# Kernel optimization log

Hardware: AMD Instinct MI355X
Metric: run time of the kernel (lower is better)

## Reference

```python
import math
import jax, jax.numpy as jnp
from jax import lax
import numpy as np

D_MODEL = 1024
BATCH = 8
SEQ = 2048
DEPTH = 2
DEC_BATCH = 32
DEC_SEQ = 4
PAST_LEN = 8192

N_EVEN = (DEPTH + 1) // 2
N_ODD = DEPTH // 2
CONV_CH_A = D_MODEL // 2
CONV_CH_B = D_MODEL // 2
IN_AB = 2 * CONV_CH_A + 3 * CONV_CH_B
KA = 31
KB = 3
KF = 3
HEAD_DIM = 64
N_HEADS = D_MODEL // HEAD_DIM
D_FF = ((8 * D_MODEL // 3 + 255) // 256) * 256
BRANCHES = ((128, 1), (512, 4), (2048, 16))
MAX_WINDOW = 2048
Q_BLOCK = 128
RMS_EPS = 1e-6
LN_EPS = 1e-5


def rms_norm(x, g):
    xf = x.astype(jnp.float32)
    y = xf * lax.rsqrt(jnp.mean(xf * xf, axis=-1, keepdims=True) + RMS_EPS)
    return (y * g.astype(jnp.float32)).astype(x.dtype)


def causal_dwconv(x, state, w):
    k = w.shape[0]
    xp = jnp.concatenate([state.astype(x.dtype), x], axis=1)
    y = lax.conv_general_dilated(xp, w.astype(x.dtype)[:, None, :], (1,), 'VALID',
                                 dimension_numbers=('NWC', 'WIO', 'NWC'),
                                 feature_group_count=x.shape[-1])
    return y, xp[:, xp.shape[1] - (k - 1):]


def conv_mixers(h, st_a, st_b, w_in, wa, ba, lg, lb, wb, w_out):
    z = h @ w_in
    ca, cb = CONV_CH_A, CONV_CH_B
    glu = z[..., :ca] * jax.nn.sigmoid(z[..., ca:2 * ca])
    a, st_a_new = causal_dwconv(glu, st_a, wa)
    af = (a + ba.astype(a.dtype)).astype(jnp.float32)
    mu = jnp.mean(af, axis=-1, keepdims=True)
    var = jnp.mean(jnp.square(af - mu), axis=-1, keepdims=True)
    an = (af - mu) * lax.rsqrt(var + LN_EPS) * lg.astype(jnp.float32) + lb.astype(jnp.float32)
    a_out = (an * jax.nn.sigmoid(an)).astype(h.dtype)
    o = 2 * ca
    gate_b = z[..., o:o + cb]
    gate_c = z[..., o + cb:o + 2 * cb]
    x_t = z[..., o + 2 * cb:o + 3 * cb]
    cbo, st_b_new = causal_dwconv(gate_c * x_t, st_b, wb)
    b_out = gate_b * cbo
    y = jnp.concatenate([a_out, b_out], axis=-1) @ w_out
    return y, st_a_new, st_b_new


def conv_ffn(h, st, w_in, wc, w_down):
    z = h @ w_in
    g, st_new = causal_dwconv(z[..., :D_FF], st, wc)
    return (jax.nn.silu(g) * z[..., D_FF:]) @ w_down, st_new


def alibi_slopes():
    return jnp.asarray(2.0 ** (-8.0 * np.arange(1, N_HEADS + 1) / N_HEADS), dtype=jnp.float32)


def qkv_split(h, w_qkv):
    b, t, _ = h.shape
    z = (h @ w_qkv).reshape(b, t, 3, N_HEADS, HEAD_DIM)
    return z[:, :, 0], z[:, :, 1], z[:, :, 2]


def dilated_branch_prompt(q, k, v, steps, dil, slopes):
    bsz, s_len, nh, hd = q.shape
    sd = s_len // dil
    qb = math.gcd(sd, Q_BLOCK)
    nb = sd // qb
    qf = q.astype(jnp.float32).reshape(bsz, nb, qb, dil, nh, hd)
    pad = ((0, 0), (steps, 0), (0, 0), (0, 0), (0, 0))
    kp = jnp.pad(k.astype(jnp.float32).reshape(bsz, sd, dil, nh, hd), pad)
    vp = jnp.pad(v.astype(jnp.float32).reshape(bsz, sd, dil, nh, hd), pad)
    start = jnp.arange(nb) * qb
    idx = start[:, None] + jnp.arange(qb + steps)[None, :]
    kb = kp[:, idx]
    vb = vp[:, idx]
    s = jnp.einsum('bnirhc,bnjrhc->bnrhij', qf, kb) * (1.0 / math.sqrt(hd))
    ii = jnp.arange(qb)[:, None]
    jj = jnp.arange(qb + steps)[None, :]
    rel = ii + steps - jj
    valid = (rel >= 0) & (rel <= steps) & ((start[:, None, None] + jj - steps) >= 0)[:, :, :]
    bias = -slopes[:, None, None] * (dil * rel).astype(jnp.float32)[None]
    s = jnp.where(valid[None, :, None, None], s + bias, -jnp.inf)
    m = jnp.max(s, axis=-1, keepdims=True)
    p = jnp.exp(s - m)
    l = jnp.sum(p, axis=-1)
    o = jnp.einsum('bnrhij,bnjrhc->bnirhc', p, vb)
    lt = jnp.transpose(l, (0, 1, 4, 2, 3))
    o = (o / lt[..., None]).reshape(bsz, s_len, nh, hd)
    lse = (jnp.transpose(m[..., 0], (0, 1, 4, 2, 3)) + jnp.log(lt)).reshape(bsz, s_len, nh)
    return o, lse


def dilated_branch_sample(q, kc, vc, buf_len, steps, dil, slopes):
    t = q.shape[1]
    hd = q.shape[-1]
    msteps = jnp.arange(steps + 1)
    idx = buf_len + jnp.arange(t)[:, None] - dil * msteps[None, :]
    valid = idx >= 0
    idxc = jnp.maximum(idx, 0)
    kg = kc.astype(jnp.float32)[:, idxc]
    vg = vc.astype(jnp.float32)[:, idxc]
    s = jnp.einsum('bthc,btmhc->bhtm', q.astype(jnp.float32), kg) * (1.0 / math.sqrt(hd))
    s = s - slopes[:, None, None] * (dil * msteps).astype(jnp.float32)[None, None, :]
    s = jnp.where(valid[None, None], s, -jnp.inf)
    m = jnp.max(s, axis=-1, keepdims=True)
    p = jnp.exp(s - m)
    l = jnp.sum(p, axis=-1)
    lt = jnp.transpose(l, (0, 2, 1))
    o = jnp.einsum('bhtm,btmhc->bthc', p, vg) / lt[..., None]
    lse = jnp.transpose(m[..., 0], (0, 2, 1)) + jnp.log(lt)
    return o, lse


def merge_branches(outs, lses):
    w = jax.nn.softmax(jnp.stack(lses, axis=0), axis=0)
    return jnp.sum(w[..., None] * jnp.stack(outs, axis=0), axis=0)


def dilated_attention_prompt(q, k, v, slopes):
    outs, lses = [], []
    for window, dil in BRANCHES:
        o, l = dilated_branch_prompt(q, k, v, window // dil, dil, slopes)
        outs.append(o)
        lses.append(l)
    return merge_branches(outs, lses)


def dilated_attention_sample(q, kc, vc, buf_len, slopes):
    outs, lses = [], []
    for window, dil in BRANCHES:
        o, l = dilated_branch_sample(q, kc, vc, buf_len, window // dil, dil, slopes)
        outs.append(o)
        lses.append(l)
    return merge_branches(outs, lses)


def setup_inputs(seed: int = 0) -> dict:
    key = jax.random.key(seed)
    ks = jax.random.split(key, 24)
    win_len = min(MAX_WINDOW, PAST_LEN)
    f32 = jnp.float32
    nrm = lambda k, shape, scale: jax.random.normal(k, shape, f32) * scale
    return {
        "x_prompt": nrm(ks[0], (BATCH, SEQ, D_MODEL), 1.0),
        "x_sample": nrm(ks[1], (DEC_BATCH, DEC_SEQ, D_MODEL), 1.0),
        "state_conv_a": nrm(ks[2], (N_EVEN, DEC_BATCH, KA - 1, CONV_CH_A), 0.5),
        "state_conv_b": nrm(ks[3], (N_EVEN, DEC_BATCH, KB - 1, CONV_CH_B), 1.0),
        "cache_k": nrm(ks[4], (N_ODD, DEC_BATCH, win_len, N_HEADS, HEAD_DIM), 1.0),
        "cache_v": nrm(ks[5], (N_ODD, DEC_BATCH, win_len, N_HEADS, HEAD_DIM), 1.0),
        "state_ffn": nrm(ks[6], (DEPTH, DEC_BATCH, KF - 1, D_FF), 1.0),
        "g_mix": 1.0 + nrm(ks[7], (DEPTH, D_MODEL), 0.02),
        "g_ffn": 1.0 + nrm(ks[8], (DEPTH, D_MODEL), 0.02),
        "g_final": 1.0 + nrm(ks[9], (D_MODEL,), 0.02),
        "w_in_ab": nrm(ks[10], (N_EVEN, D_MODEL, IN_AB), D_MODEL ** -0.5),
        "conv_a_w": nrm(ks[11], (N_EVEN, KA, CONV_CH_A), KA ** -0.5),
        "conv_a_b": nrm(ks[12], (N_EVEN, CONV_CH_A), 0.02),
        "ln_a_g": 1.0 + nrm(ks[13], (N_EVEN, CONV_CH_A), 0.02),
        "ln_a_b": nrm(ks[14], (N_EVEN, CONV_CH_A), 0.02),
        "conv_b_w": nrm(ks[15], (N_EVEN, KB, CONV_CH_B), KB ** -0.5),
        "w_out_ab": nrm(ks[16], (N_EVEN, CONV_CH_A + CONV_CH_B, D_MODEL), (CONV_CH_A + CONV_CH_B) ** -0.5),
        "w_qkv": nrm(ks[17], (N_ODD, D_MODEL, 3 * N_HEADS * HEAD_DIM), D_MODEL ** -0.5),
        "w_o": nrm(ks[18], (N_ODD, N_HEADS * HEAD_DIM, D_MODEL), (N_HEADS * HEAD_DIM) ** -0.5),
        "w_ffn_in": nrm(ks[19], (DEPTH, D_MODEL, 2 * D_FF), D_MODEL ** -0.5),
        "conv_f_w": nrm(ks[20], (DEPTH, KF, D_FF), KF ** -0.5),
        "w_down": nrm(ks[21], (DEPTH, D_FF, D_MODEL), D_FF ** -0.5),
    }


def reference(x_prompt, x_sample, state_conv_a, state_conv_b, cache_k, cache_v, state_ffn,
              g_mix, g_ffn, g_final, w_in_ab, conv_a_w, conv_a_b, ln_a_g, ln_a_b, conv_b_w, w_out_ab,
              w_qkv, w_o, w_ffn_in, conv_f_w, w_down):
    slopes = alibi_slopes()
    bp, bs = x_prompt.shape[0], x_sample.shape[0]
    buf_len = cache_k.shape[2]
    hp, hs = x_prompt, x_sample
    pa, sa, pb, sb, pk, sk, pv, sv, pf, sf = [], [], [], [], [], [], [], [], [], []
    for layer in range(DEPTH):
        i = layer // 2
        xn_p = rms_norm(hp, g_mix[layer])
        xn_s = rms_norm(hs, g_mix[layer])
        if layer % 2 == 0:
            za = jnp.zeros((bp, KA - 1, CONV_CH_A), hp.dtype)
            zb = jnp.zeros((bp, KB - 1, CONV_CH_B), hp.dtype)
            yp, na, nb_ = conv_mixers(xn_p, za, zb, w_in_ab[i], conv_a_w[i], conv_a_b[i],
                                      ln_a_g[i], ln_a_b[i], conv_b_w[i], w_out_ab[i])
            ys, ma, mb = conv_mixers(xn_s, state_conv_a[i], state_conv_b[i], w_in_ab[i], conv_a_w[i],
                                     conv_a_b[i], ln_a_g[i], ln_a_b[i], conv_b_w[i], w_out_ab[i])
            pa.append(na)
            pb.append(nb_)
            sa.append(ma)
            sb.append(mb)
        else:
            q, k, v = qkv_split(xn_p, w_qkv[i])
            att = dilated_attention_prompt(q, k, v, slopes)
            yp = att.reshape(bp, hp.shape[1], N_HEADS * HEAD_DIM).astype(hp.dtype) @ w_o[i]
            keep = min(MAX_WINDOW, k.shape[1])
            pk.append(k[:, k.shape[1] - keep:])
            pv.append(v[:, v.shape[1] - keep:])
            qs, ks_, vs_ = qkv_split(xn_s, w_qkv[i])
            kc = jnp.concatenate([cache_k[i].astype(ks_.dtype), ks_], axis=1)
            vc = jnp.concatenate([cache_v[i].astype(vs_.dtype), vs_], axis=1)
            att_s = dilated_attention_sample(qs, kc, vc, buf_len, slopes)
            ys = att_s.reshape(bs, hs.shape[1], N_HEADS * HEAD_DIM).astype(hs.dtype) @ w_o[i]
            sk.append(kc[:, kc.shape[1] - buf_len:])
            sv.append(vc[:, vc.shape[1] - buf_len:])
        hp = hp + yp
        hs = hs + ys
        zf = jnp.zeros((bp, KF - 1, D_FF), hp.dtype)
        fp, nfp = conv_ffn(rms_norm(hp, g_ffn[layer]), zf, w_ffn_in[layer], conv_f_w[layer], w_down[layer])
        fs, nfs = conv_ffn(rms_norm(hs, g_ffn[layer]), state_ffn[layer], w_ffn_in[layer], conv_f_w[layer], w_down[layer])
        hp = hp + fp
        hs = hs + fs
        pf.append(nfp)
        sf.append(nfs)
    y_prompt = rms_norm(hp, g_final)
    y_sample = rms_norm(hs, g_final)
    p_conv_a = jnp.stack(pa)
    s_conv_a = jnp.stack(sa)
    p_conv_b = jnp.stack(pb)
    s_conv_b = jnp.stack(sb)
    p_k = jnp.stack(pk)
    s_k = jnp.stack(sk)
    p_v = jnp.stack(pv)
    s_v = jnp.stack(sv)
    p_ffn = jnp.stack(pf)
    s_ffn = jnp.stack(sf)
    return (y_prompt, y_sample, p_conv_a, s_conv_a, p_conv_b, s_conv_b, p_k, s_k, p_v, s_v, p_ffn, s_ffn)
```

## Files before the change

kernel.hip:

```cpp
#include <hip/hip_runtime.h>
#include <hip/hip_cooperative_groups.h>
#include <cstdio>
#include <cstdint>
namespace cg = cooperative_groups;

#define LAS __attribute__((address_space(3)))
typedef unsigned short bf16_t;
typedef short bf16x8 __attribute__((ext_vector_type(8)));
typedef float f32x4 __attribute__((ext_vector_type(4)));
typedef float f32x2 __attribute__((ext_vector_type(2)));
typedef float f32x16 __attribute__((ext_vector_type(16)));
typedef unsigned u32x4 __attribute__((ext_vector_type(4)));
typedef unsigned u32x2 __attribute__((ext_vector_type(2)));
typedef short s16x4 __attribute__((ext_vector_type(4)));

constexpr int D = 1024, SEQ = 2048, NB = 8, MPR = NB * SEQ, NSB = 32, NST = 4, MSA = NSB * NST, MTOT = MPR + MSA, MPAD = 16640;
constexpr int DFF = 2816, NIN = 2560, CH = 512, NH = 16, HD = 64, LBUF = 2048, KA = 31;
constexpr int GAW = 1536;
constexpr float RMS_EPS = 1e-6f, LN_EPS = 1e-5f;
constexpr float LOG2E = 1.4426950408889634f;
constexpr float QSCALE = 0.125f * LOG2E;

constexpr size_t O_YP = 0;
constexpr size_t O_YS = O_YP + (size_t)MPR * D;
// ... 390 lines not shown
    for (int j = 0; j < 4; ++j) { const int n = (lane >> 3) + 8 * j; const LAS float* s = scr + (8 * c) * 33 + n;
        u32x4 o; o.x = cvt_pk_bf16(s[0 * 33], s[1 * 33]); o.y = cvt_pk_bf16(s[2 * 33], s[3 * 33]); o.z = cvt_pk_bf16(s[4 * 33], s[5 * 33]); o.w = cvt_pk_bf16(s[6 * 33], s[7 * 33]);
        *(u32x4*)(WT + (size_t)(np0 + n) * K + k0 + 8 * c) = o; }
    asm volatile("s_waitcnt lgkmcnt(0)" ::: "memory");
}
__device__ __forceinline__ int src_in_ab(int np) {
    const int pn = np >> 8, cc = np & 255, bj = cc >> 7, off = cc & 127;
    if (pn < 4) return (bj ? 512 : 0) + 128 * pn + off;
    if (pn < 8) return (bj ? 2048 : 1536) + 128 * (pn - 4) + off;
    return 1024 + 256 * (pn - 8) + cc;
}
__device__ __forceinline__ int src_ffn(int np) { const int pn = np >> 8, cc = np & 255, bj = cc >> 7, off = cc & 127; return (bj ? DFF : 0) + 128 * pn + off; }

struct Args { const float* in[22]; float* out; unsigned char* ws; };

__device__ __forceinline__ void p0_prologue(const Args& a, LAS unsigned char* lds, int gw, int NGW, int lane, int wave) {
    LAS float* scr = (LAS float*)(lds + wave * 16384);
    unsigned char* ws = a.ws;
    constexpr int I_IN = (D / 64) * (NIN / 32), I_SQ = (D / 64) * (D / 32), I_QKV = (D / 64) * (3 * D / 32), I_F = (D / 64) * (2 * DFF / 32), I_DN = (DFF / 64) * (D / 32);
    constexpr int NITEMS = I_IN + 2 * I_SQ + I_QKV + 2 * I_F + 2 * I_DN;
    for (int it = gw; it < NITEMS; it += NGW) {
        int r = it;
        if (r < I_IN) { const int nb = NIN / 32, kb = r / nb, n0 = 32 * (r % nb); transpose_item(a.in[10], D, NIN, (bf16_t*)(ws + WS_WIN), 64 * kb, n0, src_in_ab(n0), a.in[7], scr, lane); continue; } r -= I_IN;
        if (r < I_SQ) { const int nb = D / 32, kb = r / nb, n0 = 32 * (r % nb); transpose_item(a.in[16], D, D, (bf16_t*)(ws + WS_WOUT), 64 * kb, n0, n0, nullptr, scr, lane); continue; } r -= I_SQ;
        if (r < I_QKV) { const int nb = 3 * D / 32, kb = r / nb, n0 = 32 * (r % nb); transpose_item(a.in[17], D, 3 * D, (bf16_t*)(ws + WS_WQKV), 64 * kb, n0, n0, a.in[7] + D, scr, lane); continue; } r -= I_QKV;
        if (r < I_SQ) { const int nb = D / 32, kb = r / nb, n0 = 32 * (r % nb); transpose_item(a.in[18], D, D, (bf16_t*)(ws + WS_WO), 64 * kb, n0, n0, nullptr, scr, lane); continue; } r -= I_SQ;
        if (r < 2 * I_F) { const int l = r / I_F; r -= l * I_F; const int nb = 2 * DFF / 32, kb = r / nb, n0 = 32 * (r % nb);
            transpose_item(a.in[19] + (size_t)l * D * 2 * DFF, D, 2 * DFF, (bf16_t*)(ws + (l ? WS_WF1 : WS_WF0)), 64 * kb, n0, src_ffn(n0), a.in[8] + l * D, scr, lane); continue; } r -= 2 * I_F;
        { const int l = r / I_DN; r -= l * I_DN; const int nb = D / 32, kb = r / nb, n0 = 32 * (r % nb);
            transpose_item(a.in[21] + (size_t)l * DFF * D, DFF, D, (bf16_t*)(ws + (l ? WS_WD1 : WS_WD0)), 64 * kb, n0, n0, nullptr, scr, lane); }
// ... 12 lines not shown
#pragma unroll
        for (int h = 0; h < 2; ++h) { const int r = r0 + h * NGW; if (r >= MPAD) continue;
#pragma unroll
            for (int j = 0; j < 4; ++j) sq[h] += (v[h][j].x * v[h][j].x + v[h][j].y * v[h][j].y) + (v[h][j].z * v[h][j].z + v[h][j].w * v[h][j].w);
            const float s = wave_sum(sq[h]);
            u32x2* o8 = (u32x2*)(HB + (size_t)r * D) + lane;
#pragma unroll
            for (int j = 0; j < 4; ++j) { u32x2 w; w.x = cvt_pk_bf16(v[h][j].x, v[h][j].y); w.y = cvt_pk_bf16(v[h][j].z, v[h][j].w); o8[64 * j] = w; }
            if (r < MPR) { if (lane < 16) ssq[(size_t)r * 64 + lane] = (lane == 0) ? s : 0.f; } else ssq[(size_t)r * 64 + lane] = (lane == 0) ? s : 0.f; }
    }
    {
        const int tot = NSB * 26 * (CH / 4);
        for (int i = gw * 64 + lane; i < tot; i += NGW * 64) { const int sb = i / (26 * (CH / 4)), rem = i % (26 * (CH / 4));
            ((f32x4*)(a.out + O_SCA + (size_t)sb * 30 * CH))[rem] = ((const f32x4*)(a.in[2] + (size_t)sb * 30 * CH + 4 * CH))[rem]; }
    }
    {
        const size_t per = (size_t)(LBUF - NST) * D / 4;
        const size_t tot = per * NSB, stride = (size_t)NGW * 64;
        for (size_t i0 = (size_t)gw * 64 + lane; i0 < tot; i0 += 4 * stride) {
            f32x4 kv[4], vv[4];
#pragma unroll
            for (int u = 0; u < 4; ++u) { const size_t i = i0 + u * stride; if (i < tot) { const size_t sb = i / per, rem = i % per;
                kv[u] = __builtin_nontemporal_load((const f32x4*)(a.in[4] + (sb * LBUF + NST) * D) + rem); vv[u] = __builtin_nontemporal_load((const f32x4*)(a.in[5] + (sb * LBUF + NST) * D) + rem); } }
#pragma unroll
            for (int u = 0; u < 4; ++u) { const size_t i = i0 + u * stride; if (i < tot) { const size_t sb = i / per, rem = i % per;
                __builtin_nontemporal_store(kv[u], (f32x4*)(a.out + O_SK + sb * LBUF * D) + rem); __builtin_nontemporal_store(vv[u], (f32x4*)(a.out + O_SV + sb * LBUF * D) + rem); } }
        }
    }
}

__device__ __forceinline__ void p2_conv(const Args& a, LAS unsigned char* lds, int tid, int lane, int wave) {
    unsigned char* ws = a.ws;
    const bf16_t* GA = (const bf16_t*)(ws + WS_GA); bf16_t* AB = (bf16_t*)(ws + WS_AB);
    LAS float* T = (LAS float*)lds;
    for (int u = blockIdx.x; u < 512 + NSB; u += gridDim.x) {
        const float* wa = a.in[11]; const float* ba = a.in[12]; const float* lg = a.in[13]; const float* lb = a.in[14]; const float* wb = a.in[15];
        asm volatile("" : "+s"(wa), "+s"(ba), "+s"(lg), "+s"(lb), "+s"(wb));
        const bool samp = u >= 512; const int sb = u - 512;
        const int row0 = samp ? MPR + sb * NST : u * 32, nrows = samp ? NST : 32;
        const int t0 = samp ? 0 : (row0 & (SEQ - 1));
        const int nvec = (nrows + 30) * (CH / 8);
        {
            u32x4 wv[8];
// ... 148 lines not shown
                float up[8] = {bflo(uv.x), bfhi(uv.x), bflo(uv.y), bfhi(uv.y), bflo(uv.z), bfhi(uv.z), bflo(uv.w), bfhi(uv.w)};
                float o[8];
#pragma unroll
                for (int e = 0; e < 8; ++e) { const float y = w0[e] * gm2[e] + w1[e] * gm1[e] + w2[e] * g[e]; o[e] = y * sigmoidf_(y) * up[e]; gm2[e] = gm1[e]; gm1[e] = g[e]; }
                u32x4 w4; w4.x = cvt_pk_bf16(o[0], o[1]); w4.y = cvt_pk_bf16(o[2], o[3]); w4.z = cvt_pk_bf16(o[4], o[5]); w4.w = cvt_pk_bf16(o[6], o[7]);
                *(u32x4*)(U + off) = w4;
            }
        }
    }
}

constexpr int AT_OACC = 0, AT_OSTR = 65, AT_ML = 256 * AT_OSTR * 4, AT_STG = AT_ML + 2048, AT_KSTR = 144, AT_WSTG = 32 * AT_KSTR + 4096, AT_PSC = 0;
static_assert(AT_STG + NWAVES * AT_WSTG <= MISC_OFF && NWAVES * 2048 <= AT_ML, "attention LDS");
__device__ __forceinline__ int crow(int r, int hi) { return (r & 3) + 8 * (r >> 2) + 4 * hi; }

__device__ __forceinline__ void attn_task(const bf16_t* Qh, const bf16_t* Kh, const bf16_t* Vh, int dil, int cls, int s0, int nq, float slope2, int qlbase, int qlstep, bool first,
                                          LAS unsigned char* lds, int wave, int lane) {
    const int r32 = lane & 31, hi = lane >> 5;
    const int qi = r32 < nq ? r32 : nq - 1;
    const bf16_t* qp = Qh + (size_t)(cls + dil * (s0 + qi)) * D + hi * 8;
    bf16x8 qr[4];
#pragma unroll
    for (int d0 = 0; d0 < 4; ++d0) qr[d0] = *(const bf16x8*)(qp + d0 * 16);
    float m_run = -INFINITY, l_run = 0.f; f32x16 o[2]; o[0] = f32x16{}; o[1] = f32x16{};
    LAS unsigned char* kst = lds + AT_STG + wave * AT_WSTG; LAS unsigned char* vst = kst + 32 * AT_KSTR;
    const float sdil = slope2 * (float)dil;
    f32x16 cb;
#pragma unroll
    for (int r = 0; r < 16; ++r) cb[r] = -sdil * (float)(r32 - 4 * hi + 128 - ((r & 3) + 8 * (r >> 2)));
    const int i_first = s0 < 128 ? (128 - s0) >> 5 : 0;
    const int vb = ((lane >> 4) & 1) * 32 + (lane & 3) * 8 + (4 * hi + ((lane & 15) >> 2)) * 64;
#pragma clang loop unroll(disable)
    for (int i = 4; i >= i_first; --i) {
        const int kb = s0 - 128 + 32 * i;
        u32x4 kk[4], vv[4];
#pragma unroll
        for (int j = 0; j < 4; ++j) { const int kv = (lane >> 3) + 8 * j; const int sv = kb + kv < 0 ? 0 : kb + kv; const size_t ro = (size_t)(cls + dil * sv) * D + (lane & 7) * 8;
            kk[j] = *(const u32x4*)(Kh + ro); vv[j] = *(const u32x4*)(Vh + ro); }
#pragma unroll
        for (int j = 0; j < 4; ++j) { const int kv = (lane >> 3) + 8 * j; *(LAS u32x4*)(kst + kv * AT_KSTR + (lane & 7) * 16) = kk[j]; }
        asm volatile("s_waitcnt lgkmcnt(0)" ::: "memory");
        bf16x8 kf[4];
#pragma unroll
        for (int d0 = 0; d0 < 4; ++d0) kf[d0] = *(const LAS bf16x8*)(kst + r32 * AT_KSTR + d0 * 32 + hi * 16);
        const float toff = sdil * (float)(32 * i);
        f32x16 st;
#pragma unroll
        for (int r = 0; r < 16; ++r) st[r] = cb[r] + toff;
#pragma unroll
        for (int d0 = 0; d0 < 4; ++d0) st = __builtin_amdgcn_mfma_f32_32x32x16_bf16(kf[d0], qr[d0], st, 0, 0, 0);
        asm volatile("" ::: "memory");
#pragma unroll
        for (int j = 0; j < 4; ++j) { const int kv = (lane >> 3) + 8 * j, part = lane & 7;
            *(LAS u32x4*)(vst + (part >> 2) * 2048 + (kv >> 3) * 512 + (kv & 7) * 64 + (part & 3) * 16) = vv[j]; }
        if (i == 0 || i == 4 || kb < 0) {
            int cmin = (i == 0) ? r32 : 0; cmin = cmin > -kb ? cmin : -kb; const int cmax = (i == 4) ? r32 : 31;
            const int lo_ = cmin - 4 * hi, hi_ = cmax - 4 * hi;
#pragma unroll
            for (int r = 0; r < 16; ++r) { const int c = (r & 3) + 8 * (r >> 2); st[r] = (c >= lo_ && c <= hi_) ? st[r] : -INFINITY; }
        }
        float mx = fmaxf(fmaxf(st[0], st[1]), fmaxf(st[2], st[3]));
#pragma unroll
        for (int r = 4; r < 16; r += 4) mx = fmaxf(mx, fmaxf(fmaxf(st[r], st[r + 1]), fmaxf(st[r + 2], st[r + 3])));
        { auto rr = __builtin_amdgcn_permlane32_swap(__float_as_uint(mx), __float_as_uint(mx), false, false); mx = fmaxf(__uint_as_float(rr[0]), __uint_as_float(rr[1])); }
        if (__any(mx > m_run)) {
            const float m_new = fmaxf(m_run, mx);
            const float alpha = __builtin_amdgcn_exp2f(m_run - ((m_new == -INFINITY) ? 0.f : m_new));
            l_run *= alpha; m_run = m_new;
#pragma unroll
            for (int r = 0; r < 16; ++r) { o[0][r] *= alpha; o[1][r] *= alpha; }
        }
        const float m_use = (m_run == -INFINITY) ? 0.f : m_run;
        float ps = 0.f;
#pragma unroll
        for (int r = 0; r < 16; ++r) { const float p = __builtin_amdgcn_exp2f(st[r] - m_use); st[r] = p; ps += p; }
        l_run += ps;
        bf16x8 pa[2];
#pragma unroll
        for (int s = 0; s < 2; ++s) { u32x4 w; w.x = cvt_pk_bf16(st[8 * s + 0], st[8 * s + 1]); w.y = cvt_pk_bf16(st[8 * s + 2], st[8 * s + 3]); w.z = cvt_pk_bf16(st[8 * s + 4], st[8 * s + 5]); w.w = cvt_pk_bf16(st[8 * s + 6], st[8 * s + 7]);
            pa[s] = __builtin_bit_cast(bf16x8, w); }
        asm volatile("s_waitcnt lgkmcnt(0)" ::: "memory");
#pragma unroll
        for (int d0 = 0; d0 < 2; ++d0)
#pragma unroll
            for (int s = 0; s < 2; ++s) {
                const s16x4 lo = __builtin_bit_cast(s16x4, __builtin_amdgcn_ds_read_tr16_b64_v4i16((LAS s16x4*)(vst + vb + d0 * 2048 + s * 1024)));
                const s16x4 hh = __builtin_bit_cast(s16x4, __builtin_amdgcn_ds_read_tr16_b64_v4i16((LAS s16x4*)(vst + vb + d0 * 2048 + s * 1024 + 512)));
                const bf16x8 vf = (bf16x8){lo[0], lo[1], lo[2], lo[3], hh[0], hh[1], hh[2], hh[3]};
                o[d0] = __builtin_amdgcn_mfma_f32_32x32x16_bf16(vf, pa[s], o[d0], 0, 0, 0);
            }
        asm volatile("s_waitcnt lgkmcnt(0)" ::: "memory");
    }
    { auto rr = __builtin_amdgcn_permlane32_swap(__float_as_uint(l_run), __float_as_uint(l_run), false, false); l_run = __uint_as_float(rr[0]) + __uint_as_float(rr[1]); }
    if (r32 < nq) {
        const int ql = qlbase + qlstep * r32;
        LAS float* oa = (LAS float*)(lds + AT_OACC) + ql * AT_OSTR;
        LAS float* ml = (LAS float*)(lds + AT_ML) + ql * 2;
        float a_old = 0.f, a_new = 1.f, m_new = m_run, l_new = l_run;
        if (!first) { const float m_old = ml[0], l_old = ml[1]; m_new = fmaxf(m_old, m_run); const float mu = (m_new == -INFINITY) ? 0.f : m_new;
            a_old = __builtin_amdgcn_exp2f(m_old - mu); a_new = __builtin_amdgcn_exp2f(m_run - mu); l_new = l_old * a_old + l_run * a_new; }
#pragma unroll
        for (int d0 = 0; d0 < 2; ++d0)
#pragma unroll
            for (int r = 0; r < 16; ++r) { const int d = 32 * d0 + crow(r, hi); float v = o[d0][r] * a_new; if (!first) v += oa[d] * a_old; oa[d] = v; }
        asm volatile("s_waitcnt lgkmcnt(0)" ::: "memory");
        if (hi == 0) { ml[0] = m_new; ml[1] = l_new; }
    }
}

__device__ __forceinline__ void p8_attention(const Args& a, LAS unsigned char* lds, int tid, int lane, int wave, int mode) {
    unsigned char* ws = a.ws;
    const bf16_t* Q = (const bf16_t*)(ws + WS_Q); const bf16_t* K = (const bf16_t*)(ws + WS_K); const bf16_t* V = (const bf16_t*)(ws + WS_V); bf16_t* O = (bf16_t*)(ws + WS_AB);
    if (mode & 1) {
        const float* QS = (const float*)(ws + WS_QS);
        LAS float* psc = (LAS float*)(lds + AT_PSC + wave * 2048);
        for (int task = blockIdx.x * NWAVES + wave; task < NSB * NH * NST; task += gridDim.x * NWAVES) {
            const int sb = task / (NH * NST), h = (task / NST) % NH, j = task % NST;
            const float slope2 = exp2f(-0.5f * (float)(h + 1)) * LOG2E;
            const float* kc = a.in[4] + (size_t)sb * LBUF * D + h * HD; const float* vc = a.in[5] + (size_t)sb * LBUF * D + h * HD;
// ... 40 lines not shown
            if (lane < 16) { u32x2 w; w.x = cvt_pk_bf16(acc4[0] * il, acc4[1] * il); w.y = cvt_pk_bf16(acc4[2] * il, acc4[3] * il);
                *(u32x2*)(O + (size_t)(MPR + sb * NST + j) * D + h * HD + 4 * dc) = w; }
            asm volatile("s_waitcnt lgkmcnt(0)" ::: "memory");
        }
    }
    __syncthreads();
    if (mode & 2) {
    const int nun = NB * NH * 8, per_round = gridDim.x;
    for (int u0 = blockIdx.x; u0 < nun; u0 += per_round) {
        int u = u0;
        if ((gridDim.x & 7) == 0 && nun % (int)gridDim.x == 0) { const int x = blockIdx.x & 7, slot = blockIdx.x >> 3, spx = gridDim.x >> 3, rnd = u0 / per_round, j = rnd * spx + slot; u = x * (nun >> 3) + j;
            const int sq = u & 7, r4 = rnd & 3, qb = (r4 == 0) ? sq : (r4 == 1) ? 7 - sq : (r4 == 2) ? ((sq + 4) & 7) : ((3 - sq) & 7); u = (u & ~7) | qb; }
        const int qblk = u & 7, h = (u >> 3) & 15, b = u >> 7;
        const float slope2 = exp2f(-0.5f * (float)(h + 1)) * LOG2E;
        const bf16_t* Qh = Q + (size_t)b * SEQ * D + h * HD; const bf16_t* Kh = K + (size_t)b * SEQ * D + h * HD; const bf16_t* Vh = V + (size_t)b * SEQ * D + h * HD;
#pragma clang loop unroll(disable)
        for (int tk = 0; tk < 4; ++tk) {
            int dil, cls, s0, nq, qlb, qls;
            if (tk == 0) { dil = 1; cls = 0; s0 = 256 * qblk + 32 * wave; nq = 32; qlb = 32 * wave; qls = 1; }
            else if (tk == 1) { dil = 4; cls = wave & 3; s0 = 64 * qblk + 32 * (wave >> 2); nq = 32; qlb = (wave & 3) + 128 * (wave >> 2); qls = 4; }
            else { dil = 16; cls = 2 * wave + (tk - 2); s0 = 16 * qblk; nq = 16; qlb = cls; qls = 16; }
            attn_task(Qh, Kh, Vh, dil, cls, s0, nq, slope2, qlb, qls, tk == 0, lds, wave, lane);
            if (tk != 2) __syncthreads();
        }
        {
            const int ql = tid >> 1, dh = (tid & 1) * 32;
            const LAS float* oa = (const LAS float*)(lds + AT_OACC) + ql * AT_OSTR + dh;
            const float inv = __builtin_amdgcn_rcpf(((const LAS float*)(lds + AT_ML))[ql * 2 + 1]);
            bf16_t* op = O + (size_t)(b * SEQ + 256 * qblk + ql) * D + h * HD + dh;
#pragma unroll
            for (int e = 0; e < 4; ++e) { u32x4 w; w.x = cvt_pk_bf16(oa[8 * e + 0] * inv, oa[8 * e + 1] * inv); w.y = cvt_pk_bf16(oa[8 * e + 2] * inv, oa[8 * e + 3] * inv);
                w.z = cvt_pk_bf16(oa[8 * e + 4] * inv, oa[8 * e + 5] * inv); w.w = cvt_pk_bf16(oa[8 * e + 6] * inv, oa[8 * e + 7] * inv); *(u32x4*)(op + 8 * e) = w; }
        }
        __syncthreads();
    }
    }
}

// ... 158 lines not shown
#define REP_P5 1
#define REP_P6 1
#define PROBE_SKIP_EPI 0
#define REP_P7 1
#define REP_P8 1
#define REP_P8S 1
#define REP_P13 1
#define REPEAT(n) for (int rep_ = 0; rep_ < (n); ++rep_)

    for (int rep_all = 0; rep_all < REP_ALL; ++rep_all) {
    if (rep_all) { GRID_BAR(); }
    REPEAT(REP_P0) { PH(0) { PHASE_BEGIN p0_prologue(a, lds, gw, NGW, lane, wave); } if (rep_ + 1 < REP_P0) { GRID_BAR(); } }
    GRID_BAR();
    REPEAT(REP_P1) { if (rep_) { GRID_BAR(); } PH(1) {
        PHASE_BEGIN
        pg8::Gemm g{(const bf16_t*)(ws + WS_HB), (const bf16_t*)(ws + WS_WIN), MPAD, NIN, D}; pg8::StaticOrder S; S.init(MPAD, NIN, G, (int)blockIdx.x);
        pg8::EpiInAB E{(bf16_t*)(ws + WS_GA), (const float*)(ws + WS_SSQ), a.out};
        pg8::gemm_phase<pg8::EpiInAB, pg8::StaticOrder, true, true>(lds, g, S, E);
    } }
    GRID_BAR();
    REPEAT(REP_P2) { if (rep_) { GRID_BAR(); } PH(2) { PHASE_BEGIN p2_conv(a, lds, tid, lane, wave); } }
    GRID_BAR();
    REPEAT(REP_P3) { if (rep_) { GRID_BAR(); } PH(3) {
        PHASE_BEGIN
        pg8::Gemm g{(const bf16_t*)(ws + WS_AB), (const bf16_t*)(ws + WS_WOUT), MPR, D, D}; pg8::StaticOrder S; S.init(MPR, D, G, (int)blockIdx.x);
        pg8::EpiResid E{(bf16_t*)(ws + WS_HB), (float*)(ws + WS_SSQ), 0};
        pg8::gemm_phase<pg8::EpiResid, pg8::StaticOrder, true, true>(lds, g, S, E);
        sample_gemm<0, D>(lds, (const bf16_t*)(ws + WS_AB) + (size_t)MPR * D, (const bf16_t*)(ws + WS_WOUT), D, nullptr, nullptr, (bf16_t*)(ws + WS_HB) + (size_t)MPR * D,
                          (float*)(ws + WS_SSQ), nullptr, nullptr, nullptr, tid, lane, wave);
    } }
    GRID_BAR();
#pragma clang loop unroll(disable)
    for (int layer = 0; layer < 2; ++layer) {
// ... 10 lines not shown
            REPEAT(REP_P8S) { PH(8) { PHASE_BEGIN p8_attention(a, lds, tid, lane, wave, 1); } }
            REPEAT(REP_P8) { if (rep_) { GRID_BAR(); } PH(8) { PHASE_BEGIN p8_attention(a, lds, tid, lane, wave, 2); } }
            GRID_BAR();
            PH(9) {
                PHASE_BEGIN
                pg8::Gemm g{(const bf16_t*)(ws + WS_AB), (const bf16_t*)(ws + WS_WO), MPR, D, D}; pg8::StaticOrder S; S.init(MPR, D, G, (int)blockIdx.x);
                pg8::EpiResid E{(bf16_t*)(ws + WS_HB), (float*)(ws + WS_SSQ), 0};
                pg8::gemm_phase<pg8::EpiResid, pg8::StaticOrder, true, true>(lds, g, S, E);
                sample_gemm<0, D>(lds, (const bf16_t*)(ws + WS_AB) + (size_t)MPR * D, (const bf16_t*)(ws + WS_WO), D, nullptr, nullptr, (bf16_t*)(ws + WS_HB) + (size_t)MPR * D,
                                  (float*)(ws + WS_SSQ), nullptr, nullptr, nullptr, tid, lane, wave);
            }
            GRID_BAR();
        }
        REPEAT(REP_P4) { if (rep_) { GRID_BAR(); } PH(4) {
            PHASE_BEGIN
            pg8::Gemm g{(const bf16_t*)(ws + WS_HB), (const bf16_t*)(ws + (layer ? WS_WF1 : WS_WF0)), MPAD, 2 * DFF, D}; pg8::StaticOrder S; S.init(MPAD, 2 * DFF, G, (int)blockIdx.x);
            pg8::EpiFfn E{(bf16_t*)(ws + WS_ZG), (bf16_t*)(ws + WS_ZU), (bf16_t*)(ws + WS_U), (float*)(ws + WS_SG), (float*)(ws + WS_SU), a.in[20] + (size_t)layer * 3 * DFF, (const float*)(ws + WS_SSQ), a.out, layer};
            pg8::gemm_phase<pg8::EpiFfn, pg8::StaticOrder, true, true>(lds, g, S, E);
        } }
        GRID_BAR();
        REPEAT(REP_P5) { if (rep_) { GRID_BAR(); } PH(5) { PHASE_BEGIN p5_fix(a, layer, blockIdx.x * NTHREADS + tid, G * NTHREADS); } }
        GRID_BAR();
        REPEAT(REP_P6) { if (rep_) { GRID_BAR(); } PH(6) {
            PHASE_BEGIN
            pg8::Gemm g{(const bf16_t*)(ws + WS_U), (const bf16_t*)(ws + (layer ? WS_WD1 : WS_WD0)), MPR, D, DFF}; pg8::StaticOrder S; S.init(MPR, D, G, (int)blockIdx.x);
            const bool real_ = (rep_ + 1 == REP_P6);
            pg8::EpiResid E{(bf16_t*)(ws + WS_HB), real_ ? (float*)(ws + WS_SSQ) : (float*)(ws + WS_ZU), real_ ? 0 : 1};
            pg8::gemm_phase<pg8::EpiResid, pg8::StaticOrder, true, true>(lds, g, S, E);
            if (real_) sample_gemm<0, DFF>(lds, (const bf16_t*)(ws + WS_U) + (size_t)MPR * DFF, (const bf16_t*)(ws + (layer ? WS_WD1 : WS_WD0)), D, nullptr, nullptr, (bf16_t*)(ws + WS_HB) + (size_t)MPR * D,
                                (float*)(ws + WS_SSQ), nullptr, nullptr, nullptr, tid, lane, wave);
        } }
        GRID_BAR();
    }
// ... 24 lines not shown
```

Baseline: 1.477 ms.

## Overlap KV cache copy with GEMM phases and pair attention branch tasks

Splits the large sample KV-cache copy so that only part of it runs in the prologue. The remaining chunks run on a few spare blocks during the input-projection and FFN GEMM phases, which are given fewer blocks (224/240 of 256). Separately, the attention kernel now processes two branch tasks interleaved in one loop (attn_task2) with a split merge step, giving more independent MFMA work and fewer syncs. The trade-off is fewer blocks for the GEMMs and higher register pressure in attention.

Measured after the change: 1.441 ms, median of 2. 1.03x faster.

```diff
diff --git a/kernel.hip b/kernel.hip
--- a/kernel.hip
+++ b/kernel.hip
@@ -428,6 +428,23 @@
 
 struct Args { const float* in[22]; float* out; unsigned char* ws; };
 
+__device__ __forceinline__ void copy_range(const Args& a, size_t lo, size_t hi, int bi, int nb, int tid) {
+    const size_t per = (size_t)(LBUF - NST) * D / 4;
+    const size_t stride = (size_t)nb * NTHREADS;
+    for (size_t i0 = lo + (size_t)bi * NTHREADS + tid; i0 < hi; i0 += 8 * stride) {
+        f32x4 kv[8], vv[8];
+#pragma unroll
+        for (int u = 0; u < 8; ++u) { const size_t i = i0 + u * stride; if (i < hi) { const size_t sb = i / per, rem = i % per;
+            kv[u] = __builtin_nontemporal_load((const f32x4*)(a.in[4] + (sb * LBUF + NST) * D) + rem); vv[u] = __builtin_nontemporal_load((const f32x4*)(a.in[5] + (sb * LBUF + NST) * D) + rem); } }
+#pragma unroll
+        for (int u = 0; u < 8; ++u) { const size_t i = i0 + u * stride; if (i < hi) { const size_t sb = i / per, rem = i % per;
+            __builtin_nontemporal_store(kv[u], (f32x4*)(a.out + O_SK + sb * LBUF * D) + rem); __builtin_nontemporal_store(vv[u], (f32x4*)(a.out + O_SV + sb * LBUF * D) + rem); } }
+    }
+}
+constexpr int FR_P1 = 5, FR_P4 = 5, FR_P10 = 5, GE_P1 = 224, GE_FF = 240;
+constexpr size_t CP_TOT = (size_t)(LBUF - NST) * D / 4 * NSB;
+constexpr size_t CP_C0 = CP_TOT * (64 - FR_P1 - FR_P4 - FR_P10) / 64, CP_C1 = CP_C0 + CP_TOT * FR_P1 / 64, CP_C2 = CP_C1 + CP_TOT * FR_P4 / 64;
+
 __device__ __forceinline__ void p0_prologue(const Args& a, LAS unsigned char* lds, int gw, int NGW, int lane, int wave) {
     LAS float* scr = (LAS float*)(lds + wave * 16384);
     unsigned char* ws = a.ws;
@@ -470,19 +487,7 @@
         for (int i = gw * 64 + lane; i < tot; i += NGW * 64) { const int sb = i / (26 * (CH / 4)), rem = i % (26 * (CH / 4));
             ((f32x4*)(a.out + O_SCA + (size_t)sb * 30 * CH))[rem] = ((const f32x4*)(a.in[2] + (size_t)sb * 30 * CH + 4 * CH))[rem]; }
     }
-    {
-        const size_t per = (size_t)(LBUF - NST) * D / 4;
-        const size_t tot = per * NSB, stride = (size_t)NGW * 64;
-        for (size_t i0 = (size_t)gw * 64 + lane; i0 < tot; i0 += 4 * stride) {
-            f32x4 kv[4], vv[4];
-#pragma unroll
-            for (int u = 0; u < 4; ++u) { const size_t i = i0 + u * stride; if (i < tot) { const size_t sb = i / per, rem = i % per;
-                kv[u] = __builtin_nontemporal_load((const f32x4*)(a.in[4] + (sb * LBUF + NST) * D) + rem); vv[u] = __builtin_nontemporal_load((const f32x4*)(a.in[5] + (sb * LBUF + NST) * D) + rem); } }
-#pragma unroll
-            for (int u = 0; u < 4; ++u) { const size_t i = i0 + u * stride; if (i < tot) { const size_t sb = i / per, rem = i % per;
-                __builtin_nontemporal_store(kv[u], (f32x4*)(a.out + O_SK + sb * LBUF * D) + rem); __builtin_nontemporal_store(vv[u], (f32x4*)(a.out + O_SV + sb * LBUF * D) + rem); } }
-        }
-    }
+    copy_range(a, 0, CP_C0, blockIdx.x, gridDim.x, threadIdx.x);
 }
 
 __device__ __forceinline__ void p2_conv(const Args& a, LAS unsigned char* lds, int tid, int lane, int wave) {
@@ -661,95 +666,128 @@
 static_assert(AT_STG + NWAVES * AT_WSTG <= MISC_OFF && NWAVES * 2048 <= AT_ML, "attention LDS");
 __device__ __forceinline__ int crow(int r, int hi) { return (r & 3) + 8 * (r >> 2) + 4 * hi; }
 
-__device__ __forceinline__ void attn_task(const bf16_t* Qh, const bf16_t* Kh, const bf16_t* Vh, int dil, int cls, int s0, int nq, float slope2, int qlbase, int qlstep, bool first,
-                                          LAS unsigned char* lds, int wave, int lane) {
+struct AttnRes { f32x16 o0, o1; float m, l; };
+#define AT_KLOAD(X, kk_, vv_) _Pragma("unroll") for (int j = 0; j < 4; ++j) { const int kv_ = (lane >> 3) + 8 * j; const int sv_ = kb##X + kv_ < 0 ? 0 : kb##X + kv_; \
+        const size_t ro_ = (size_t)(cls##X + dil##X * sv_) * D + (lane & 7) * 8; kk_[j] = *(const u32x4*)(Kh + ro_); vv_[j] = *(const u32x4*)(Vh + ro_); }
+#define AT_CB() asm volatile("" ::: "memory")
+__device__ __forceinline__ void attn_task2(const bf16_t* Qh, const bf16_t* Kh, const bf16_t* Vh, float slope2,
+                                           int dilA, int clsA, int s0A, int nqA, int dilB, int clsB, int s0B, int nqB,
+                                           LAS unsigned char* lds, int wave, int lane, AttnRes& RA, AttnRes& RB) {
+    asm volatile("" : "+v"(lane));
     const int r32 = lane & 31, hi = lane >> 5;
-    const int qi = r32 < nq ? r32 : nq - 1;
-    const bf16_t* qp = Qh + (size_t)(cls + dil * (s0 + qi)) * D + hi * 8;
-    bf16x8 qr[4];
-#pragma unroll
-    for (int d0 = 0; d0 < 4; ++d0) qr[d0] = *(const bf16x8*)(qp + d0 * 16);
-    float m_run = -INFINITY, l_run = 0.f; f32x16 o[2]; o[0] = f32x16{}; o[1] = f32x16{};
+    const int qa_ = r32 < nqA ? r32 : nqA - 1, qb_ = r32 < nqB ? r32 : nqB - 1;
+    const bf16_t* qpA = Qh + (size_t)(clsA + dilA * (s0A + qa_)) * D + hi * 8; const bf16_t* qpB = Qh + (size_t)(clsB + dilB * (s0B + qb_)) * D + hi * 8;
+    bf16x8 qrA[4], qrB[4];
+#pragma unroll
+    for (int d0 = 0; d0 < 4; ++d0) { qrA[d0] = *(const bf16x8*)(qpA + d0 * 16); qrB[d0] = *(const bf16x8*)(qpB + d0 * 16); }
+    float mA = -INFINITY, lA = 0.f, mB = -INFINITY, lB = 0.f;
+    f32x16 oA0 = f32x16{}, oA1 = f32x16{}, oB0 = f32x16{}, oB1 = f32x16{};
     LAS unsigned char* kst = lds + AT_STG + wave * AT_WSTG; LAS unsigned char* vst = kst + 32 * AT_KSTR;
-    const float sdil = slope2 * (float)dil;
-    f32x16 cb;
-#pragma unroll
-    for (int r = 0; r < 16; ++r) cb[r] = -sdil * (float)(r32 - 4 * hi + 128 - ((r & 3) + 8 * (r >> 2)));
-    const int i_first = s0 < 128 ? (128 - s0) >> 5 : 0;
+    const float sdA = slope2 * (float)dilA, sdB = slope2 * (float)dilB;
+    const float lbase = (float)(r32 - 4 * hi + 128);
+    const int ifA = s0A < 128 ? (128 - s0A) >> 5 : 0, ifB = s0B < 128 ? (128 - s0B) >> 5 : 0, imin = ifA < ifB ? ifA : ifB;
     const int vb = ((lane >> 4) & 1) * 32 + (lane & 3) * 8 + (4 * hi + ((lane & 15) >> 2)) * 64;
 #pragma clang loop unroll(disable)
-    for (int i = 4; i >= i_first; --i) {
-        const int kb = s0 - 128 + 32 * i;
-        u32x4 kk[4], vv[4];
-#pragma unroll
-        for (int j = 0; j < 4; ++j) { const int kv = (lane >> 3) + 8 * j; const int sv = kb + kv < 0 ? 0 : kb + kv; const size_t ro = (size_t)(cls + dil * sv) * D + (lane & 7) * 8;
-            kk[j] = *(const u32x4*)(Kh + ro); vv[j] = *(const u32x4*)(Vh + ro); }
-#pragma unroll
-        for (int j = 0; j < 4; ++j) { const int kv = (lane >> 3) + 8 * j; *(LAS u32x4*)(kst + kv * AT_KSTR + (lane & 7) * 16) = kk[j]; }
-        asm volatile("s_waitcnt lgkmcnt(0)" ::: "memory");
-        bf16x8 kf[4];
-#pragma unroll
-        for (int d0 = 0; d0 < 4; ++d0) kf[d0] = *(const LAS bf16x8*)(kst + r32 * AT_KSTR + d0 * 32 + hi * 16);
-        const float toff = sdil * (float)(32 * i);
-        f32x16 st;
-#pragma unroll
-        for (int r = 0; r < 16; ++r) st[r] = cb[r] + toff;
-#pragma unroll
-        for (int d0 = 0; d0 < 4; ++d0) st = __builtin_amdgcn_mfma_f32_32x32x16_bf16(kf[d0], qr[d0], st, 0, 0, 0);
-        asm volatile("" ::: "memory");
-#pragma unroll
-        for (int j = 0; j < 4; ++j) { const int kv = (lane >> 3) + 8 * j, part = lane & 7;
-            *(LAS u32x4*)(vst + (part >> 2) * 2048 + (kv >> 3) * 512 + (kv & 7) * 64 + (part & 3) * 16) = vv[j]; }
-        if (i == 0 || i == 4 || kb < 0) {
-            int cmin = (i == 0) ? r32 : 0; cmin = cmin > -kb ? cmin : -kb; const int cmax = (i == 4) ? r32 : 31;
-            const int lo_ = cmin - 4 * hi, hi_ = cmax - 4 * hi;
-#pragma unroll
-            for (int r = 0; r < 16; ++r) { const int c = (r & 3) + 8 * (r >> 2); st[r] = (c >= lo_ && c <= hi_) ? st[r] : -INFINITY; }
-        }
-        float mx = fmaxf(fmaxf(st[0], st[1]), fmaxf(st[2], st[3]));
-#pragma unroll
-        for (int r = 4; r < 16; r += 4) mx = fmaxf(mx, fmaxf(fmaxf(st[r], st[r + 1]), fmaxf(st[r + 2], st[r + 3])));
-        { auto rr = __builtin_amdgcn_permlane32_swap(__float_as_uint(mx), __float_as_uint(mx), false, false); mx = fmaxf(__uint_as_float(rr[0]), __uint_as_float(rr[1])); }
-        if (__any(mx > m_run)) {
-            const float m_new = fmaxf(m_run, mx);
-            const float alpha = __builtin_amdgcn_exp2f(m_run - ((m_new == -INFINITY) ? 0.f : m_new));
-            l_run *= alpha; m_run = m_new;
-#pragma unroll
-            for (int r = 0; r < 16; ++r) { o[0][r] *= alpha; o[1][r] *= alpha; }
-        }
-        const float m_use = (m_run == -INFINITY) ? 0.f : m_run;
-        float ps = 0.f;
-#pragma unroll
-        for (int r = 0; r < 16; ++r) { const float p = __builtin_amdgcn_exp2f(st[r] - m_use); st[r] = p; ps += p; }
-        l_run += ps;
-        bf16x8 pa[2];
-#pragma unroll
-        for (int s = 0; s < 2; ++s) { u32x4 w; w.x = cvt_pk_bf16(st[8 * s + 0], st[8 * s + 1]); w.y = cvt_pk_bf16(st[8 * s + 2], st[8 * s + 3]); w.z = cvt_pk_bf16(st[8 * s + 4], st[8 * s + 5]); w.w = cvt_pk_bf16(st[8 * s + 6], st[8 * s + 7]);
-            pa[s] = __builtin_bit_cast(bf16x8, w); }
-        asm volatile("s_waitcnt lgkmcnt(0)" ::: "memory");
-#pragma unroll
-        for (int d0 = 0; d0 < 2; ++d0)
-#pragma unroll
-            for (int s = 0; s < 2; ++s) {
-                const s16x4 lo = __builtin_bit_cast(s16x4, __builtin_amdgcn_ds_read_tr16_b64_v4i16((LAS s16x4*)(vst + vb + d0 * 2048 + s * 1024)));
-                const s16x4 hh = __builtin_bit_cast(s16x4, __builtin_amdgcn_ds_read_tr16_b64_v4i16((LAS s16x4*)(vst + vb + d0 * 2048 + s * 1024 + 512)));
-                const bf16x8 vf = (bf16x8){lo[0], lo[1], lo[2], lo[3], hh[0], hh[1], hh[2], hh[3]};
-                o[d0] = __builtin_amdgcn_mfma_f32_32x32x16_bf16(vf, pa[s], o[d0], 0, 0, 0);
-            }
-        asm volatile("s_waitcnt lgkmcnt(0)" ::: "memory");
-    }
-    { auto rr = __builtin_amdgcn_permlane32_swap(__float_as_uint(l_run), __float_as_uint(l_run), false, false); l_run = __uint_as_float(rr[0]) + __uint_as_float(rr[1]); }
+    for (int i = 4; i >= imin; --i) {
+        const int kbA = s0A - 128 + 32 * i, kbB = s0B - 128 + 32 * i;
+        u32x4 kkA[4], vvA[4], kkB[4], vvB[4];
+        AT_KLOAD(A, kkA, vvA)
+        AT_KLOAD(B, kkB, vvB)
+        bf16x8 kfA[4], kfB[4]; s16x4 tlA[4], thA[4];
+#pragma unroll
+        for (int j = 0; j < 4; ++j) *(LAS u32x4*)(kst + ((lane >> 3) + 8 * j) * AT_KSTR + (lane & 7) * 16) = kkA[j];
+        AT_CB();
+#pragma unroll
+        for (int d0 = 0; d0 < 4; ++d0) kfA[d0] = *(const LAS bf16x8*)(kst + r32 * AT_KSTR + d0 * 32 + hi * 16);
+        AT_CB();
+#pragma unroll
+        for (int j = 0; j < 4; ++j) *(LAS u32x4*)(kst + ((lane >> 3) + 8 * j) * AT_KSTR + (lane & 7) * 16) = kkB[j];
+        AT_CB();
+#pragma unroll
+        for (int d0 = 0; d0 < 4; ++d0) kfB[d0] = *(const LAS bf16x8*)(kst + r32 * AT_KSTR + d0 * 32 + hi * 16);
+        AT_CB();
+#pragma unroll
+        for (int j = 0; j < 4; ++j) { const int kv = (lane >> 3) + 8 * j, part = lane & 7; const int off_ = (part >> 2) * 2048 + (kv >> 3) * 512 + (kv & 7) * 64 + (part & 3) * 16;
+            *(LAS u32x4*)(kst + off_) = vvA[j]; *(LAS u32x4*)(vst + off_) = vvB[j]; }
+        AT_CB();
+#pragma unroll
+        for (int q = 0; q < 4; ++q) { tlA[q] = __builtin_bit_cast(s16x4, __builtin_amdgcn_ds_read_tr16_b64_v4i16((LAS s16x4*)(kst + vb + (q >> 1) * 2048 + (q & 1) * 1024)));
+                                      thA[q] = __builtin_bit_cast(s16x4, __builtin_amdgcn_ds_read_tr16_b64_v4i16((LAS s16x4*)(kst + vb + (q >> 1) * 2048 + (q & 1) * 1024 + 512))); }
+        AT_CB();
+        f32x16 stA, stB;
+        { const float tA = sdA * ((float)(32 * i) - lbase), tB = sdB * ((float)(32 * i) - lbase);
+#pragma unroll
+          for (int r = 0; r < 16; ++r) { const float c_r = (float)((r & 3) + 8 * (r >> 2)); stA[r] = tA + sdA * c_r; stB[r] = tB + sdB * c_r; } }
+#pragma unroll
+        for (int d0 = 0; d0 < 4; ++d0) { stA = __builtin_amdgcn_mfma_f32_32x32x16_bf16(kfA[d0], qrA[d0], stA, 0, 0, 0); stB = __builtin_amdgcn_mfma_f32_32x32x16_bf16(kfB[d0], qrB[d0], stB, 0, 0, 0); }
+        if (i == 0 || i == 4 || kbA < 0 || kbB < 0) {
+            int cminA = (i == 0) ? r32 : 0; cminA = cminA > -kbA ? cminA : -kbA; int cminB = (i == 0) ? r32 : 0; cminB = cminB > -kbB ? cminB : -kbB;
+            const int cmax = (i == 4) ? r32 : 31;
+            const int loA = cminA - 4 * hi, loB = cminB - 4 * hi, hi_ = cmax - 4 * hi;
+#pragma unroll
+            for (int r = 0; r < 16; ++r) { const int c = (r & 3) + 8 * (r >> 2); stA[r] = (c >= loA && c <= hi_) ? stA[r] : -INFINITY; stB[r] = (c >= loB && c <= hi_) ? stB[r] : -INFINITY; }
+        }
+        float mxA = fmaxf(fmaxf(stA[0], stA[1]), fmaxf(stA[2], stA[3])), mxB = fmaxf(fmaxf(stB[0], stB[1]), fmaxf(stB[2], stB[3]));
+#pragma unroll
+        for (int r = 4; r < 16; r += 4) { mxA = fmaxf(mxA, fmaxf(fmaxf(stA[r], stA[r + 1]), fmaxf(stA[r + 2], stA[r + 3]))); mxB = fmaxf(mxB, fmaxf(fmaxf(stB[r], stB[r + 1]), fmaxf(stB[r + 2], stB[r + 3]))); }
+        { auto ra = __builtin_amdgcn_permlane32_swap(__float_as_uint(mxA), __float_as_uint(mxA), false, false); mxA = fmaxf(__uint_as_float(ra[0]), __uint_as_float(ra[1]));
+          auto rb = __builtin_amdgcn_permlane32_swap(__float_as_uint(mxB), __float_as_uint(mxB), false, false); mxB = fmaxf(__uint_as_float(rb[0]), __uint_as_float(rb[1])); }
+        if (__any((mxA > mA) || (mxB > mB))) {
+            const float nA = fmaxf(mA, mxA), nB = fmaxf(mB, mxB);
+            const float alA = __builtin_amdgcn_exp2f(mA - ((nA == -INFINITY) ? 0.f : nA)), alB = __builtin_amdgcn_exp2f(mB - ((nB == -INFINITY) ? 0.f : nB));
+            const float fA = (nA == mA) ? 1.0f : alA, fB = (nB == mB) ? 1.0f : alB;
+            lA *= fA; lB *= fB; mA = nA; mB = nB;
+#pragma unroll
+            for (int r = 0; r < 16; ++r) { oA0[r] *= fA; oA1[r] *= fA; oB0[r] *= fB; oB1[r] *= fB; }
+        }
+        const float muA = (mA == -INFINITY) ? 0.f : mA, muB = (mB == -INFINITY) ? 0.f : mB;
+        float psA = 0.f, psB = 0.f;
+#pragma unroll
+        for (int r = 0; r < 16; ++r) { const float pA = __builtin_amdgcn_exp2f(stA[r] - muA), pB = __builtin_amdgcn_exp2f(stB[r] - muB); stA[r] = pA; stB[r] = pB; psA += pA; psB += pB; }
+        lA += psA; lB += psB;
+        bf16x8 paA[2], paB[2];
+#pragma unroll
+        for (int s_ = 0; s_ < 2; ++s_) {
+            u32x4 w; w.x = cvt_pk_bf16(stA[8 * s_ + 0], stA[8 * s_ + 1]); w.y = cvt_pk_bf16(stA[8 * s_ + 2], stA[8 * s_ + 3]); w.z = cvt_pk_bf16(stA[8 * s_ + 4], stA[8 * s_ + 5]); w.w = cvt_pk_bf16(stA[8 * s_ + 6], stA[8 * s_ + 7]);
+            paA[s_] = __builtin_bit_cast(bf16x8, w);
+            w.x = cvt_pk_bf16(stB[8 * s_ + 0], stB[8 * s_ + 1]); w.y = cvt_pk_bf16(stB[8 * s_ + 2], stB[8 * s_ + 3]); w.z = cvt_pk_bf16(stB[8 * s_ + 4], stB[8 * s_ + 5]); w.w = cvt_pk_bf16(stB[8 * s_ + 6], stB[8 * s_ + 7]);
+            paB[s_] = __builtin_bit_cast(bf16x8, w); }
+#pragma unroll
+        for (int s_ = 0; s_ < 2; ++s_) {
+            { const int q = s_; const bf16x8 vf = (bf16x8){tlA[q][0], tlA[q][1], tlA[q][2], tlA[q][3], thA[q][0], thA[q][1], thA[q][2], thA[q][3]}; oA0 = __builtin_amdgcn_mfma_f32_32x32x16_bf16(vf, paA[s_], oA0, 0, 0, 0); }
+            { const int q = 2 + s_; const bf16x8 vf = (bf16x8){tlA[q][0], tlA[q][1], tlA[q][2], tlA[q][3], thA[q][0], thA[q][1], thA[q][2], thA[q][3]}; oA1 = __builtin_amdgcn_mfma_f32_32x32x16_bf16(vf, paA[s_], oA1, 0, 0, 0); }
+        }
+        AT_CB();
+        s16x4 tlB[4], thB[4];
+#pragma unroll
+        for (int q = 0; q < 4; ++q) { tlB[q] = __builtin_bit_cast(s16x4, __builtin_amdgcn_ds_read_tr16_b64_v4i16((LAS s16x4*)(vst + vb + (q >> 1) * 2048 + (q & 1) * 1024)));
+                                      thB[q] = __builtin_bit_cast(s16x4, __builtin_amdgcn_ds_read_tr16_b64_v4i16((LAS s16x4*)(vst + vb + (q >> 1) * 2048 + (q & 1) * 1024 + 512))); }
+        AT_CB();
+#pragma unroll
+        for (int s_ = 0; s_ < 2; ++s_) {
+            { const int q = s_; const bf16x8 vf = (bf16x8){tlB[q][0], tlB[q][1], tlB[q][2], tlB[q][3], thB[q][0], thB[q][1], thB[q][2], thB[q][3]}; oB0 = __builtin_amdgcn_mfma_f32_32x32x16_bf16(vf, paB[s_], oB0, 0, 0, 0); }
+            { const int q = 2 + s_; const bf16x8 vf = (bf16x8){tlB[q][0], tlB[q][1], tlB[q][2], tlB[q][3], thB[q][0], thB[q][1], thB[q][2], thB[q][3]}; oB1 = __builtin_amdgcn_mfma_f32_32x32x16_bf16(vf, paB[s_], oB1, 0, 0, 0); }
+        }
+        AT_CB();
+    }
+    { auto ra = __builtin_amdgcn_permlane32_swap(__float_as_uint(lA), __float_as_uint(lA), false, false); lA = __uint_as_float(ra[0]) + __uint_as_float(ra[1]);
+      auto rb = __builtin_amdgcn_permlane32_swap(__float_as_uint(lB), __float_as_uint(lB), false, false); lB = __uint_as_float(rb[0]) + __uint_as_float(rb[1]); }
+    RA.o0 = oA0; RA.o1 = oA1; RA.m = mA; RA.l = lA; RB.o0 = oB0; RB.o1 = oB1; RB.m = mB; RB.l = lB;
+}
+#undef AT_KLOAD
+#undef AT_CB
+__device__ __forceinline__ void attn_merge(const AttnRes& R, int nq, int qlbase, int qlstep, bool first, LAS unsigned char* lds, int lane) {
+    asm volatile("" : "+v"(lane));
+    const int r32 = lane & 31, hi = lane >> 5;
     if (r32 < nq) {
         const int ql = qlbase + qlstep * r32;
         LAS float* oa = (LAS float*)(lds + AT_OACC) + ql * AT_OSTR;
         LAS float* ml = (LAS float*)(lds + AT_ML) + ql * 2;
-        float a_old = 0.f, a_new = 1.f, m_new = m_run, l_new = l_run;
-        if (!first) { const float m_old = ml[0], l_old = ml[1]; m_new = fmaxf(m_old, m_run); const float mu = (m_new == -INFINITY) ? 0.f : m_new;
-            a_old = __builtin_amdgcn_exp2f(m_old - mu); a_new = __builtin_amdgcn_exp2f(m_run - mu); l_new = l_old * a_old + l_run * a_new; }
-#pragma unroll
-        for (int d0 = 0; d0 < 2; ++d0)
-#pragma unroll
-            for (int r = 0; r < 16; ++r) { const int d = 32 * d0 + crow(r, hi); float v = o[d0][r] * a_new; if (!first) v += oa[d] * a_old; oa[d] = v; }
+        float a_old = 0.f, a_new = 1.f, m_new = R.m, l_new = R.l;
+        if (!first) { const float m_old = ml[0], l_old = ml[1]; m_new = fmaxf(m_old, R.m); const float mu = (m_new == -INFINITY) ? 0.f : m_new;
+            a_old = __builtin_amdgcn_exp2f(m_old - mu); a_new = __builtin_amdgcn_exp2f(R.m - mu); l_new = l_old * a_old + R.l * a_new; }
+#pragma unroll
+        for (int r = 0; r < 16; ++r) { const int d = crow(r, hi); float v0 = R.o0[r] * a_new, v1 = R.o1[r] * a_new; if (!first) { v0 += oa[d] * a_old; v1 += oa[32 + d] * a_old; } oa[d] = v0; oa[32 + d] = v1; }
         asm volatile("s_waitcnt lgkmcnt(0)" ::: "memory");
         if (hi == 0) { ml[0] = m_new; ml[1] = l_new; }
     }
@@ -820,14 +858,17 @@
         const int qblk = u & 7, h = (u >> 3) & 15, b = u >> 7;
         const float slope2 = exp2f(-0.5f * (float)(h + 1)) * LOG2E;
         const bf16_t* Qh = Q + (size_t)b * SEQ * D + h * HD; const bf16_t* Kh = K + (size_t)b * SEQ * D + h * HD; const bf16_t* Vh = V + (size_t)b * SEQ * D + h * HD;
-#pragma clang loop unroll(disable)
-        for (int tk = 0; tk < 4; ++tk) {
-            int dil, cls, s0, nq, qlb, qls;
-            if (tk == 0) { dil = 1; cls = 0; s0 = 256 * qblk + 32 * wave; nq = 32; qlb = 32 * wave; qls = 1; }
-            else if (tk == 1) { dil = 4; cls = wave & 3; s0 = 64 * qblk + 32 * (wave >> 2); nq = 32; qlb = (wave & 3) + 128 * (wave >> 2); qls = 4; }
-            else { dil = 16; cls = 2 * wave + (tk - 2); s0 = 16 * qblk; nq = 16; qlb = cls; qls = 16; }
-            attn_task(Qh, Kh, Vh, dil, cls, s0, nq, slope2, qlb, qls, tk == 0, lds, wave, lane);
-            if (tk != 2) __syncthreads();
+        {
+            AttnRes RA, RB;
+            attn_task2(Qh, Kh, Vh, slope2, 1, 0, 256 * qblk + 32 * wave, 32, 4, wave & 3, 64 * qblk + 32 * (wave >> 2), 32, lds, wave, lane, RA, RB);
+            attn_merge(RA, 32, 32 * wave, 1, true, lds, lane);
+            __syncthreads();
+            attn_merge(RB, 32, (wave & 3) + 128 * (wave >> 2), 4, false, lds, lane);
+            __syncthreads();
+            attn_task2(Qh, Kh, Vh, slope2, 16, 2 * wave, 16 * qblk, 16, 16, 2 * wave + 1, 16 * qblk, 16, lds, wave, lane, RA, RB);
+            attn_merge(RA, 16, 2 * wave, 16, false, lds, lane);
+            attn_merge(RB, 16, 2 * wave + 1, 16, false, lds, lane);
+            __syncthreads();
         }
         {
             const int ql = tid >> 1, dh = (tid & 1) * 32;
@@ -1016,9 +1057,13 @@
     GRID_BAR();
     REPEAT(REP_P1) { if (rep_) { GRID_BAR(); } PH(1) {
         PHASE_BEGIN
-        pg8::Gemm g{(const bf16_t*)(ws + WS_HB), (const bf16_t*)(ws + WS_WIN), MPAD, NIN, D}; pg8::StaticOrder S; S.init(MPAD, NIN, G, (int)blockIdx.x);
+        const int ge = (G == 256) ? GE_P1 : G;
+        if ((int)blockIdx.x < ge) {
+        pg8::Gemm g{(const bf16_t*)(ws + WS_HB), (const bf16_t*)(ws + WS_WIN), MPAD, NIN, D}; pg8::StaticOrder S; S.init(MPAD, NIN, ge, (int)blockIdx.x);
         pg8::EpiInAB E{(bf16_t*)(ws + WS_GA), (const float*)(ws + WS_SSQ), a.out};
         pg8::gemm_phase<pg8::EpiInAB, pg8::StaticOrder, true, true>(lds, g, S, E);
+        } else copy_range(a, CP_C0, CP_C1, (int)blockIdx.x - ge, G - ge, tid);
+        if (ge == G && rep_ == 0) copy_range(a, CP_C0, CP_C1, blockIdx.x, G, tid);
     } }
     GRID_BAR();
     REPEAT(REP_P2) { if (rep_) { GRID_BAR(); } PH(2) { PHASE_BEGIN p2_conv(a, lds, tid, lane, wave); } }
@@ -1059,9 +1104,14 @@
         }
         REPEAT(REP_P4) { if (rep_) { GRID_BAR(); } PH(4) {
             PHASE_BEGIN
-            pg8::Gemm g{(const bf16_t*)(ws + WS_HB), (const bf16_t*)(ws + (layer ? WS_WF1 : WS_WF0)), MPAD, 2 * DFF, D}; pg8::StaticOrder S; S.init(MPAD, 2 * DFF, G, (int)blockIdx.x);
+            const int ge = (G == 256) ? GE_FF : G;
+            const size_t clo = layer ? CP_C2 : CP_C1, chi = layer ? CP_TOT : CP_C2;
+            if ((int)blockIdx.x >= ge) { if (rep_ == 0) copy_range(a, clo, chi, (int)blockIdx.x - ge, G - ge, tid); } else {
+            pg8::Gemm g{(const bf16_t*)(ws + WS_HB), (const bf16_t*)(ws + (layer ? WS_WF1 : WS_WF0)), MPAD, 2 * DFF, D}; pg8::StaticOrder S; S.init(MPAD, 2 * DFF, ge, (int)blockIdx.x);
             pg8::EpiFfn E{(bf16_t*)(ws + WS_ZG), (bf16_t*)(ws + WS_ZU), (bf16_t*)(ws + WS_U), (float*)(ws + WS_SG), (float*)(ws + WS_SU), a.in[20] + (size_t)layer * 3 * DFF, (const float*)(ws + WS_SSQ), a.out, layer};
             pg8::gemm_phase<pg8::EpiFfn, pg8::StaticOrder, true, true>(lds, g, S, E);
+            }
+            if (ge == G && rep_ == 0) copy_range(a, clo, chi, blockIdx.x, G, tid);
         } }
         GRID_BAR();
         REPEAT(REP_P5) { if (rep_) { GRID_BAR(); } PH(5) { PHASE_BEGIN p5_fix(a, layer, blockIdx.x * NTHREADS + tid, G * NTHREADS); } }
```
